# Kernel optimization log

Measured on AMD Instinct MI355X. Metric: run time of the kernel, lower is better.

## Reference

```python
"""Hybrid streaming-encoder residual block (DEPTH layers), chunk-causal.

Per layer (macaron layout, pre-RMSNorm, plain residual adds):
  h = h + 0.5 * SwiGLU_1(RMSNorm(h))
  h = h + W_out [ ChunkRelAttn(group A) || MultiScalePool(group B) ]   (parallel head groups,
        both fed by ONE combined input projection of RMSNorm(h))
  h = h + CrossAttn(RMSNorm(h), RMSNorm(mem))                          (4 heads, 256 memory tokens)
  h = h + 0.5 * SwiGLU_2(RMSNorm(h))
final RMSNorm.

Inputs:  x (BATCH, SEQ, D_MODEL) float32, mem (BATCH, 256, D_MODEL) float32, plus weights.
Output:  (BATCH, SEQ, D_MODEL).
"""
import jax, jax.numpy as jnp
from jax import lax

D_MODEL = 2048
BATCH = 16
SEQ = 2048
DEPTH = 1

CHUNK = 64
LEFT_CHUNKS = 8
BAND = (LEFT_CHUNKS + 1) * CHUNK

D_MIX = D_MODEL
D_ATTN = D_MIX // 2
ATTN_HEADS = 16
ATTN_HEAD_DIM = D_ATTN // ATTN_HEADS
REL_CLIP = 128
D_POOL = D_MIX - D_ATTN
POOL_WINDOWS = (2, 4, 8, 16)
N_POOL_GROUPS = len(POOL_WINDOWS)
POOL_GROUP_DIM = D_POOL // N_POOL_GROUPS
D_IN = 3 * D_ATTN + D_POOL

N_MEM = 256
CROSS_HEADS = 4
CROSS_HEAD_DIM = 128
D_CROSS = CROSS_HEADS * CROSS_HEAD_DIM

D_FF = ((8 * D_MODEL // 3) + 255) // 256 * 256
FFN_RES_WEIGHT = 0.5
EPS = 1e-6
NEG_INF = -1e30


def rmsnorm(x, g):
    xf = x.astype(jnp.float32)
    y = xf * lax.rsqrt(jnp.mean(xf * xf, axis=-1, keepdims=True) + EPS)
    return (y * g.astype(jnp.float32)).astype(x.dtype)


def swiglu(x, w_gate, w_up, w_down):
    return (jax.nn.silu(x @ w_gate) * (x @ w_up)) @ w_down


def chunk_rel_attention(q, k, v, rel_table):
    """q,k,v: (B, S, H, Dh). Each chunk of CHUNK queries attends to its own chunk and
    the LEFT_CHUNKS previous chunks (a BAND-long key band), plus a per-head learned bias
    indexed by the clipped relative distance (query pos - key pos)."""
    B, S, H, Dh = q.shape
    nc = S // CHUNK
    pad = LEFT_CHUNKS * CHUNK
    kp = jnp.pad(k, ((0, 0), (pad, 0), (0, 0), (0, 0)))
    vp = jnp.pad(v, ((0, 0), (pad, 0), (0, 0), (0, 0)))
    q_band = pad + jnp.arange(CHUNK)
    rel = q_band[:, None] - jnp.arange(BAND)[None, :]
    rel_idx = jnp.clip(rel, -REL_CLIP, REL_CLIP) + REL_CLIP
    bias = rel_table[:, rel_idx].astype(jnp.float32)
    scale = Dh ** -0.5
    qc = q.reshape(B, nc, CHUNK, H, Dh).transpose(1, 0, 2, 3, 4)

    def one_chunk(args):
        c, qb = args
        start = c * CHUNK
        kb = lax.dynamic_slice_in_dim(kp, start, BAND, axis=1)
        vb = lax.dynamic_slice_in_dim(vp, start, BAND, axis=1)
        s = jnp.einsum('bqhd,bkhd->bhqk', qb, kb).astype(jnp.float32) * scale + bias[None]
        valid = (start + jnp.arange(BAND)) >= pad
        s = jnp.where(valid[None, None, None, :], s, NEG_INF)
        p = jax.nn.softmax(s, axis=-1).astype(vb.dtype)
        return jnp.einsum('bhqk,bkhd->bqhd', p, vb)

    out = lax.map(one_chunk, (jnp.arange(nc), qc))
    return out.transpose(1, 0, 2, 3, 4).reshape(B, S, H * Dh)


def multiscale_pool(u, w_pool, pool_scale):
    """u: (B, S, D_POOL) split into N_POOL_GROUPS channel groups; group g takes the
    trailing mean over POOL_WINDOWS[g] frames (cumulative-sum form, fewer frames at the
    start) minus the frame itself, then a per-group linear map and per-channel scale."""
    B, S, _ = u.shape
    uf = u.astype(jnp.float32)
    cs = jnp.concatenate([jnp.zeros((B, 1, D_POOL), jnp.float32), jnp.cumsum(uf, axis=1)], axis=1)
    t = jnp.arange(S)
    diffs = []
    for g, w in enumerate(POOL_WINDOWS):
        lo = jnp.maximum(t + 1 - w, 0)
        count = (t + 1 - lo).astype(jnp.float32)
        csg = cs[..., g * POOL_GROUP_DIM:(g + 1) * POOL_GROUP_DIM]
        mean = (csg[:, 1:] - csg[:, lo]) / count[None, :, None]
        diffs.append(mean - uf[..., g * POOL_GROUP_DIM:(g + 1) * POOL_GROUP_DIM])
    d = jnp.stack(diffs, axis=2).astype(u.dtype)
    y = jnp.einsum('bsgc,gcd->bsgd', d, w_pool).reshape(B, S, D_POOL)
    return y * pool_scale


def memory_cross_attention(h, mem, w_cq, w_ckv, w_co):
    B, S, _ = h.shape
    q = (h @ w_cq).reshape(B, S, CROSS_HEADS, CROSS_HEAD_DIM)
    kv = mem @ w_ckv
    k = kv[..., :D_CROSS].reshape(B, N_MEM, CROSS_HEADS, CROSS_HEAD_DIM)
    v = kv[..., D_CROSS:].reshape(B, N_MEM, CROSS_HEADS, CROSS_HEAD_DIM)
    s = jnp.einsum('bshd,bmhd->bhsm', q, k).astype(jnp.float32) * (CROSS_HEAD_DIM ** -0.5)
    p = jax.nn.softmax(s, axis=-1).astype(v.dtype)
    o = jnp.einsum('bhsm,bmhd->bshd', p, v).reshape(B, S, D_CROSS)
    return o @ w_co


def setup_inputs(seed: int = 0) -> dict:
    key = jax.random.key(seed)
    ks = jax.random.split(key, 24)
    f32 = jnp.float32

    def w(k, shape, fan_in):
        return jax.random.normal(k, shape, f32) * (fan_in ** -0.5)

    def gain(k, shape):
        return 1.0 + 0.05 * jax.random.normal(k, shape, f32)

    L = DEPTH
    return {
        "x": jax.random.normal(ks[0], (BATCH, SEQ, D_MODEL), f32),
        "mem": jax.random.normal(ks[1], (BATCH, N_MEM, D_MODEL), f32),
        "ffn1_norm": gain(ks[2], (L, D_MODEL)),
        "ffn1_w_gate": w(ks[3], (L, D_MODEL, D_FF), D_MODEL),
        "ffn1_w_up": w(ks[4], (L, D_MODEL, D_FF), D_MODEL),
        "ffn1_w_down": w(ks[5], (L, D_FF, D_MODEL), D_FF),
        "mix_norm": gain(ks[6], (L, D_MODEL)),
        "w_in": w(ks[7], (L, D_MODEL, D_IN), D_MODEL),
        "rel_bias": 0.5 * jax.random.normal(ks[8], (L, ATTN_HEADS, 2 * REL_CLIP + 1), f32),
        "w_pool": w(ks[9], (L, N_POOL_GROUPS, POOL_GROUP_DIM, POOL_GROUP_DIM), POOL_GROUP_DIM),
        "pool_scale": gain(ks[10], (L, D_POOL)),
        "w_out": w(ks[11], (L, D_MIX, D_MODEL), D_MIX),
        "cross_norm": gain(ks[12], (L, D_MODEL)),
        "mem_norm": gain(ks[13], (L, D_MODEL)),
        "w_cq": w(ks[14], (L, D_MODEL, D_CROSS), D_MODEL),
        "w_ckv": w(ks[15], (L, D_MODEL, 2 * D_CROSS), D_MODEL),
        "w_co": w(ks[16], (L, D_CROSS, D_MODEL), D_CROSS),
        "ffn2_norm": gain(ks[17], (L, D_MODEL)),
        "ffn2_w_gate": w(ks[18], (L, D_MODEL, D_FF), D_MODEL),
        "ffn2_w_up": w(ks[19], (L, D_MODEL, D_FF), D_MODEL),
        "ffn2_w_down": w(ks[20], (L, D_FF, D_MODEL), D_FF),
        "final_norm": gain(ks[21], (D_MODEL,)),
    }


def reference(x, mem, ffn1_norm, ffn1_w_gate, ffn1_w_up, ffn1_w_down, mix_norm, w_in,
              rel_bias, w_pool, pool_scale, w_out, cross_norm, mem_norm, w_cq, w_ckv, w_co,
              ffn2_norm, ffn2_w_gate, ffn2_w_up, ffn2_w_down, final_norm):
    B, S, _ = x.shape
    h = x
    for l in range(DEPTH):
        h = h + FFN_RES_WEIGHT * swiglu(rmsnorm(h, ffn1_norm[l]), ffn1_w_gate[l], ffn1_w_up[l], ffn1_w_down[l])
        z = rmsnorm(h, mix_norm[l]) @ w_in[l]
        q = z[..., 0 * D_ATTN:1 * D_ATTN].reshape(B, S, ATTN_HEADS, ATTN_HEAD_DIM)
        k = z[..., 1 * D_ATTN:2 * D_ATTN].reshape(B, S, ATTN_HEADS, ATTN_HEAD_DIM)
        v = z[..., 2 * D_ATTN:3 * D_ATTN].reshape(B, S, ATTN_HEADS, ATTN_HEAD_DIM)
        u = z[..., 3 * D_ATTN:]
        y_attn = chunk_rel_attention(q, k, v, rel_bias[l])
        y_pool = multiscale_pool(u, w_pool[l], pool_scale[l])
        h = h + jnp.concatenate([y_attn, y_pool], axis=-1) @ w_out[l]
        h = h + memory_cross_attention(rmsnorm(h, cross_norm[l]), rmsnorm(mem, mem_norm[l]),
                                       w_cq[l], w_ckv[l], w_co[l])
        h = h + FFN_RES_WEIGHT * swiglu(rmsnorm(h, ffn2_norm[l]), ffn2_w_gate[l], ffn2_w_up[l], ffn2_w_down[l])
    return rmsnorm(h, final_norm)
```

## Files before the change

kernel.hip:

```cpp
#include <hip/hip_runtime.h>
#include <hip/hip_cooperative_groups.h>
#include <cstdio>
#include <cstdint>
namespace cg = cooperative_groups;

#define LAS __attribute__((address_space(3)))
typedef unsigned short bf16_t;
typedef short bf16x8 __attribute__((ext_vector_type(8)));
typedef float f32x4 __attribute__((ext_vector_type(4)));
typedef float f32x2 __attribute__((ext_vector_type(2)));
typedef unsigned u32x4 __attribute__((ext_vector_type(4)));
typedef unsigned u32x2 __attribute__((ext_vector_type(2)));

constexpr int BATCH = 16, SEQ = 2048, DM = 2048, MTOK = BATCH * SEQ;
constexpr int DFF = 5632, DIN = 4096, DATT = 1024, DPOOL = 1024, NMEM = 256, DCROSS = 512;
constexpr int NREL = 257;
constexpr float EPS = 1e-6f;
constexpr float LOG2E = 1.4426950408889634f;

constexpr size_t MiB = 1u << 20;
constexpr size_t WS_ROWSS = 0;
constexpr size_t WS_BAR = 896 * 1024, WS_BAR_BYTES = 16384;
constexpr size_t WS_WGU1 = 1 * MiB, WS_WD1 = 45 * MiB, WS_WIN = 67 * MiB, WS_WP = 83 * MiB, WS_WOUT = 84 * MiB, WS_WCQ = 92 * MiB,
                 WS_WCKV = 94 * MiB, WS_WCO = 98 * MiB, WS_WGU2 = 100 * MiB, WS_WD2 = 144 * MiB;
// ... 8 lines not shown
constexpr size_t WS_KC = 854 * MiB;
constexpr size_t WS_VCT = 858 * MiB;
constexpr size_t WS_KF = 862 * MiB;
constexpr size_t WS_END = 926 * MiB;

#ifndef REP_G1NULL
#define REP_G1NULL 0
#endif
#ifndef REP_SYNC
#define REP_SYNC 0
#endif
#ifndef REP_G2
#define REP_G2 0
#endif
#ifndef REP_G2NULL
#define REP_G2NULL 0
#endif
#ifndef REP_ATTC
#define REP_ATTC 0
#endif
#ifndef REP_XATT
#define REP_XATT 1
#endif
#ifndef REP_P0
#define REP_P0 1
#endif
#ifndef REP_G1
#define REP_G1 1
#endif
#ifndef REP_ATT
#define REP_ATT 1
#endif
#ifndef REP_G3
#define REP_G3 1
#endif
constexpr int LDS_BYTES = 147456;

__device__ __forceinline__ unsigned cvt_pk_bf16(float lo, float hi) { unsigned r; asm volatile("v_cvt_pk_bf16_f32 %0, %1, %2" : "=v"(r) : "v"(lo), "v"(hi)); return r; }
__device__ __forceinline__ float bf_lo(unsigned w) { return __uint_as_float(w << 16); }
__device__ __forceinline__ float bf_hi(unsigned w) { return __uint_as_float(w & 0xffff0000u); }
__device__ __forceinline__ float wave_sum(float v) {
#pragma unroll
    for (int o = 1; o < 64; o <<= 1) v += __shfl_xor(v, o);
    return v;
}

namespace pg8 {
constexpr int BM = 256, BK = 64, HALF = 128, HTB = HALF * BK * 2, STAGE_BYTES = 8 * HTB, NXCD = 8;
__host__ __device__ __forceinline__ int lds_byte(int r, int c) { const int st = (r >> 4) * 2 + (c >> 5), rr = r & 15, cc = c & 31, ob = rr * 64 + cc * 2; return st * 1024 + (ob ^ (((ob >> 9) & 1) << 5)); }
__host__ __device__ __forceinline__ void stage_rc(int b, int& R, int& C) { const int st = b / 1024, sb = b % 1024, swz = sb ^ (((sb >> 9) & 1) << 5); R = (st >> 1) * 16 + swz / 64; C = (st & 1) * 32 + (swz % 64) / 2; }
__host__ __device__ __forceinline__ int perm32(int rho) { const int n = rho >> 4, i = rho & 15; return 8 * (i >> 2) + 4 * n + (i & 3); }

struct Unit { int pm, pn; };
struct Gemm { const bf16_t* A; const bf16_t* Bt; int lda, ldb, K, a_pn_step; };

struct StaticOrder {
    int nM, nN, nwg, G, c, WGM, rev;
    __device__ void init(int M, int N, int G_, int c_, int wgm = 8, int rev_ = 0) { nM = M / BM; nN = N / BM; nwg = nM * nN; G = G_; c = c_; WGM = wgm; rev = rev_; }
    __device__ bool next(int i, Unit& u) const {
        const int nr = (nwg + G - 1) / G; if (i >= nr) return false;
        long L = (long)(rev ? nr - 1 - i : i) * G + c;
        if (L >= nwg) { if (!rev) return false; L = (long)(nr - 2 - i) * G + c; if (i + 1 >= nr) return false; }
        int wgid = (int)L; { const int q = nwg / NXCD, r = nwg % NXCD, xcd = wgid % NXCD, off = wgid / NXCD; wgid = (xcd < r ? xcd * (q + 1) : r * (q + 1) + (xcd - r) * q) + off; }
        const int nig = WGM * nN, gid = wgid / nig, fm = gid * WGM, gsz = (nM - fm) < WGM ? (nM - fm) : WGM;
        u.pm = fm + ((wgid % nig) % gsz); u.pn = (wgid % nig) / gsz; return true;
    }
};

template <int FMD> struct EpiBf {
    bf16_t* O; int ldc; int col_off; const float* rowss; const float* colscale; int t_lo, t_hi, t_rows, t_cols; bf16_t* VT; int k_lo, k_hi; bf16_t* KF;
    __device__ __forceinline__ void operator()(const f32x4 (&acc)[2][2][4][2], const Unit& u, int wr, int wc, int fr, int fq) const {
        const int row0 = u.pm * BM + wr * 64 + fr, cl = wc * 32 + 8 * fq;
        const bool tr = (u.pn >= t_lo) && (u.pn < t_hi);
        constexpr bool FM = FMD != 0;
        constexpr int FDH = FM ? FMD : 64, FKS = FDH / 32, FROWS = (FMD == 128) ? NMEM : SEQ, FNH = (FMD == 128) ? 4 : 16, FTPB = FROWS / 64;
        const bool kfm = FM && (u.pn >= k_lo) && (u.pn < k_hi);
        f32x4 cs[2][2]; float rsv[8];
#pragma unroll
        for (int bj = 0; bj < 2; ++bj)
#pragma unroll
            for (int n = 0; n < 2; ++n) cs[bj][n] = colscale ? *(const f32x4*)(colscale + u.pn * BM + bj * HALF + cl + 4 * n) : (f32x4){1.f, 1.f, 1.f, 1.f};
#pragma unroll
        for (int i = 0; i < 8; ++i) rsv[i] = rowss ? rowss[row0 + (i >> 2) * HALF + (i & 3) * 16] : 0.f;
        asm volatile("" ::: "memory");
#pragma unroll
        for (int ai = 0; ai < 2; ++ai)
#pragma unroll
            for (int m = 0; m < 4; ++m) {
                const int row = row0 + ai * HALF + m * 16;
                const float rsc = rowss ? __builtin_amdgcn_rsqf(rsv[ai * 4 + m] * (1.0f / DM) + EPS) : 1.0f;
#pragma unroll
                for (int bj = 0; bj < 2; ++bj) {
                    const f32x4 v0 = acc[ai][bj][m][0] * rsc * cs[bj][0], v1 = acc[ai][bj][m][1] * rsc * cs[bj][1];
                    u32x4 w; w.x = cvt_pk_bf16(v0[0], v0[1]); w.y = cvt_pk_bf16(v0[2], v0[3]); w.z = cvt_pk_bf16(v1[0], v1[1]); w.w = cvt_pk_bf16(v1[2], v1[3]);
                    if (FM && (kfm || tr)) {
                        const int c = (u.pn - (kfm ? k_lo : t_lo)) * BM + bj * HALF + cl, hh = c / FDH, d = c % FDH;
                        const int bb = row / FROWS, s = row % FROWS, tile = s >> 6, k = s & 63;
                        const size_t tbase = ((size_t)((bb * FNH + hh) * FTPB + tile)) * (64 * FDH);
                        if (kfm) {
                            const int kb = k >> 5, r = k & 31, mt = kb * 2 + ((r >> 2) & 1), fra = (r >> 3) * 4 + (r & 3), ks = d >> 5, fqa = (d >> 3) & 3;
                            *(u32x4*)(KF + tbase + ((mt * FKS + ks) * 64 + fqa * 16 + fra) * 8) = w;
                        } else {
                            const int dt = d >> 4, fra0 = d & 15, kb = k >> 5, fqa = (k & 31) >> 3, e8 = k & 7;
                            bf16_t* p = VT + tbase + ((dt * 2 + kb) * 64 + fqa * 16 + fra0) * 8 + e8;
                            p[0] = (bf16_t)(w.x & 0xffffu); p[8] = (bf16_t)(w.x >> 16); p[16] = (bf16_t)(w.y & 0xffffu); p[24] = (bf16_t)(w.y >> 16);
                            p[32] = (bf16_t)(w.z & 0xffffu); p[40] = (bf16_t)(w.z >> 16); p[48] = (bf16_t)(w.w & 0xffffu); p[56] = (bf16_t)(w.w >> 16);
                        }
// ... 12 lines not shown
struct EpiSwiglu {
    bf16_t* O; int ldc; const float* rowss;
    __device__ __forceinline__ void operator()(const f32x4 (&acc)[2][2][4][2], const Unit& u, int wr, int wc, int fr, int fq) const {
        const int row0 = u.pm * BM + wr * 64 + fr, cl = wc * 32 + 8 * fq;
        float rsv[8];
#pragma unroll
        for (int i = 0; i < 8; ++i) rsv[i] = rowss[row0 + (i >> 2) * HALF + (i & 3) * 16];
        asm volatile("" ::: "memory");
#pragma unroll
        for (int ai = 0; ai < 2; ++ai)
#pragma unroll
            for (int m = 0; m < 4; ++m) {
                const int row = row0 + ai * HALF + m * 16;
                const float rsc = __builtin_amdgcn_rsqf(rsv[ai * 4 + m] * (1.0f / DM) + EPS);
                const f32x4 g0 = acc[ai][0][m][0] * rsc, g1 = acc[ai][0][m][1] * rsc, u0 = acc[ai][1][m][0] * rsc, u1 = acc[ai][1][m][1] * rsc;
                u32x4 w;
                w.x = cvt_pk_bf16(silu_mul(g0[0], u0[0]), silu_mul(g0[1], u0[1])); w.y = cvt_pk_bf16(silu_mul(g0[2], u0[2]), silu_mul(g0[3], u0[3]));
                w.z = cvt_pk_bf16(silu_mul(g1[0], u1[0]), silu_mul(g1[1], u1[1])); w.w = cvt_pk_bf16(silu_mul(g1[2], u1[2]), silu_mul(g1[3], u1[3]));
                *(u32x4*)(O + (size_t)row * ldc + u.pn * HALF + cl) = w;
            }
    }
};
template <bool F32IN> struct EpiRes {
    const float* hin_f; bf16_t* hb; float* rowss_out; float alpha;
    static constexpr int DEPTH = F32IN ? 2 : 4, NV = F32IN ? 4 : 2;
    __device__ __forceinline__ void ld(f32x4 (&hv)[4], size_t off) const {
        if (F32IN) { hv[0] = *(const f32x4*)(hin_f + off); hv[1] = *(const f32x4*)(hin_f + off + 4); hv[2] = *(const f32x4*)(hin_f + off + HALF); hv[3] = *(const f32x4*)(hin_f + off + HALF + 4); }
        else { hv[0] = __builtin_bit_cast(f32x4, *(const u32x4*)(hb + off)); hv[1] = __builtin_bit_cast(f32x4, *(const u32x4*)(hb + off + HALF)); }
    }
    __device__ __forceinline__ void operator()(const f32x4 (&acc)[2][2][4][2], const Unit& u, int wr, int wc, int fr, int fq) const {
        const int row0 = u.pm * BM + wr * 64 + fr, cl = u.pn * BM + wc * 32 + 8 * fq;
        f32x4 hv[DEPTH][4];
#pragma unroll
        for (int gi = 0; gi < DEPTH; ++gi) ld(hv[gi], (size_t)(row0 + (gi >> 2) * HALF + (gi & 3) * 16) * DM + cl);
#pragma unroll
        for (int gi = 0; gi < 8; ++gi) {
            const int ai = gi >> 2, m = gi & 3, cb = gi % DEPTH;
            asm volatile("" ::: "memory");
            const int row = row0 + ai * HALF + m * 16; const size_t off = (size_t)row * DM + cl;
            float ss = 0.f;
            u32x4 wv[2];
#pragma unroll
            for (int bj = 0; bj < 2; ++bj) {
                f32x4 o0, o1;
                if (F32IN) { o0 = hv[cb][2 * bj]; o1 = hv[cb][2 * bj + 1]; }
                else { const u32x4 q = __builtin_bit_cast(u32x4, hv[cb][bj]); o0 = (f32x4){bf_lo(q.x), bf_hi(q.x), bf_lo(q.y), bf_hi(q.y)}; o1 = (f32x4){bf_lo(q.z), bf_hi(q.z), bf_lo(q.w), bf_hi(q.w)}; }
                const f32x4 h0 = o0 + acc[ai][bj][m][0] * alpha, h1 = o1 + acc[ai][bj][m][1] * alpha;
                ss += (h0[0] * h0[0] + h0[1] * h0[1]) + (h0[2] * h0[2] + h0[3] * h0[3]) + (h1[0] * h1[0] + h1[1] * h1[1]) + (h1[2] * h1[2] + h1[3] * h1[3]);
                wv[bj].x = cvt_pk_bf16(h0[0], h0[1]); wv[bj].y = cvt_pk_bf16(h0[2], h0[3]); wv[bj].z = cvt_pk_bf16(h1[0], h1[1]); wv[bj].w = cvt_pk_bf16(h1[2], h1[3]);
            }
            if (gi + DEPTH < 8) ld(hv[cb], (size_t)(row0 + ((gi + DEPTH) >> 2) * HALF + ((gi + DEPTH) & 3) * 16) * DM + cl);
            *(u32x4*)(hb + off) = wv[0]; *(u32x4*)(hb + off + HALF) = wv[1];
            ss += __shfl_xor(ss, 16); ss += __shfl_xor(ss, 32);
            if (rowss_out && fq == 0) unsafeAtomicAdd(rowss_out + row, ss);
        }
    }
};

struct EpiNull {
    __device__ __forceinline__ void operator()(const f32x4 (&acc)[2][2][4][2], const Unit& u, int wr, int wc, int fr, int fq) const {
#pragma unroll
        for (int ai = 0; ai < 2; ++ai)
#pragma unroll
            for (int bj = 0; bj < 2; ++bj)
#pragma unroll
                for (int m = 0; m < 4; ++m) asm volatile("" :: "v"(acc[ai][bj][m][0]), "v"(acc[ai][bj][m][1]));
    }
};

template <class Epi, bool ALIGN_EPI = true, int AUX_A = 0>
__device__ __forceinline__ void gemm_phase(LAS unsigned char* lds, const Gemm g, const StaticOrder& S, const Epi& E) {
    int tid_l = threadIdx.x; asm volatile("" : "+v"(tid_l));
    const int tid = tid_l, wid = __builtin_amdgcn_readfirstlane(tid >> 6), lane = tid & 63, wr = wid >> 2, wc = wid & 3, fr = lane & 15, fq = lane >> 4;
    const int K = g.K, nt = K / BK;
    unsigned voffA[2], voffB[2];
#pragma unroll
    for (int i = 0; i < 2; ++i) { int R, C; stage_rc(tid * 16 + i * 8192, R, C); const int Rb = (R & ~31) + perm32(R & 31);
        voffA[i] = (unsigned)(R * g.lda + C) * 2u; voffB[i] = (unsigned)(Rb * g.ldb + C) * 2u; }
    const size_t kstep = (size_t)(BK * 2);
    const size_t hstepA = (size_t)HALF * g.lda * 2, hstepB = (size_t)HALF * g.ldb * 2;
    const size_t tstepA = 2 * hstepA, tstepB = 2 * hstepB;
    const unsigned ldsw = (unsigned)wid * 1024u;
    const int aoff = lds_byte(wr * 64 + fr, fq * 8), boff = lds_byte(wc * 32 + fr, fq * 8);
#define PG8_SA(b, h) (((b) * 2 + (h)) * HTB)
#define PG8_SB(b, h) ((4 + (b) * 2 + (h)) * HTB)
#define PG8_STAGE_X(bufoff, gbase, voff, aux) do { _Pragma("unroll") for (int _i = 0; _i < 2; ++_i) \
        __builtin_amdgcn_global_load_lds((const unsigned*)((const char*)(gbase) + (voff)[_i]), (LAS unsigned*)(lds + (bufoff) + ldsw + _i * 8192), 16, 0, aux); } while (0)
#define PG8_STAGE(bufoff, gbase, voff) PG8_STAGE_X(bufoff, gbase, voff, 0)
#define PG8_LDA(dst, b, h) do { _Pragma("unroll") for (int m = 0; m < 4; ++m) _Pragma("unroll") for (int k = 0; k < 2; ++k) dst[m][k] = *(const LAS bf16x8*)(lds + PG8_SA(b, h) + aoff + m * 2048 + k * 1024); } while (0)
#define PG8_LDB(dst, b, h) do { _Pragma("unroll") for (int n = 0; n < 2; ++n) _Pragma("unroll") for (int k = 0; k < 2; ++k) dst[n][k] = *(const LAS bf16x8*)(lds + PG8_SB(b, h) + boff + n * 2048 + k * 1024); } while (0)
#define PG8_MMA(ai, bj, At, Bt) do { __builtin_amdgcn_s_setprio(1); _Pragma("unroll") for (int m = 0; m < 4; ++m) _Pragma("unroll") for (int n = 0; n < 2; ++n) _Pragma("unroll") for (int k = 0; k < 2; ++k) \
        acc[ai][bj][m][n] = __builtin_amdgcn_mfma_f32_16x16x32_bf16(Bt[n][k], At[m][k], acc[ai][bj][m][n], 0, 0, 0); __builtin_amdgcn_s_setprio(0); } while (0)
#define PG8_WAIT_V(n) asm volatile("s_waitcnt vmcnt(" #n ")" ::: "memory")
#define PG8_WAIT_L(n) asm volatile("s_waitcnt lgkmcnt(" #n ")" ::: "memory")
#define PG8_BAR __builtin_amdgcn_s_barrier()
#define PG8_SCHED __builtin_amdgcn_sched_barrier(0)
    Unit cur, nxt; int ui = 0;
    if (!S.next(0, cur)) return;
    f32x4 acc[2][2][4][2];
#pragma unroll
    for (int a = 0; a < 2; ++a)
#pragma unroll
        for (int b = 0; b < 2; ++b)
#pragma unroll
            for (int m = 0; m < 4; ++m)
#pragma unroll
                for (int n = 0; n < 2; ++n) acc[a][b][m][n] = (f32x4){0.f, 0.f, 0.f, 0.f};
    bf16x8 At[4][2], B0[2][2], B1[2][2];
    const char* cA = (const char*)g.A + (size_t)cur.pm * tstepA + (size_t)cur.pn * g.a_pn_step; const char* cB = (const char*)g.Bt + (size_t)cur.pn * tstepB;
    PG8_STAGE(PG8_SB(0, 0), cB, voffB); PG8_STAGE(PG8_SB(0, 1), cB + hstepB, voffB); PG8_STAGE_X(PG8_SA(0, 0), cA, voffA, AUX_A); PG8_STAGE_X(PG8_SA(0, 1), cA + hstepA, voffA, AUX_A);
    if (wr == 1) PG8_BAR;
    PG8_WAIT_V(2); PG8_BAR;
    PG8_STAGE(PG8_SB(1, 0), cB + kstep, voffB); PG8_STAGE_X(PG8_SA(1, 0), cA + kstep, voffA, AUX_A); PG8_STAGE(PG8_SB(1, 1), cB + hstepB + kstep, voffB);
    PG8_WAIT_V(6); PG8_BAR;
    for (;;) {
        const bool has_next = S.next(ui + 1, nxt);
        const char* nA = has_next ? (const char*)g.A + (size_t)nxt.pm * tstepA + (size_t)nxt.pn * g.a_pn_step : cA; const char* nB = has_next ? (const char*)g.Bt + (size_t)nxt.pn * tstepB : cB;
        for (int t = 0; t < nt; t += 2) {
            const bool last = (t == nt - 2);
            const char* a1 = cA + (size_t)(t + 1) * kstep;
            const char* a2 = last ? nA : cA + (size_t)(t + 2) * kstep; const char* b2 = last ? nB : cB + (size_t)(t + 2) * kstep;
            const char* a3 = a2 + kstep; const char* b3 = b2 + kstep;
            PG8_LDB(B0, 0, 0); PG8_LDB(B1, 0, 1); PG8_SCHED; PG8_LDA(At, 0, 0); PG8_STAGE_X(PG8_SA(1, 1), a1 + hstepA, voffA, AUX_A);
            PG8_WAIT_V(8); PG8_WAIT_L(0); PG8_BAR; PG8_MMA(0, 0, At, B0); PG8_MMA(0, 1, At, B1); PG8_BAR; PG8_SCHED;
            PG8_LDA(At, 0, 1); PG8_STAGE(PG8_SB(0, 0), b2, voffB); PG8_STAGE(PG8_SB(0, 1), b2 + hstepB, voffB); PG8_STAGE_X(PG8_SA(0, 0), a2, voffA, AUX_A);
            PG8_WAIT_V(8); PG8_WAIT_L(0); PG8_BAR; PG8_MMA(1, 0, At, B0); PG8_MMA(1, 1, At, B1); PG8_BAR; PG8_SCHED;
            PG8_LDB(B0, 1, 0); PG8_LDB(B1, 1, 1); PG8_SCHED; PG8_LDA(At, 1, 0); PG8_STAGE_X(PG8_SA(0, 1), a2 + hstepA, voffA, AUX_A);
            PG8_WAIT_V(8); PG8_WAIT_L(0); PG8_BAR; PG8_MMA(0, 0, At, B0); PG8_MMA(0, 1, At, B1); PG8_BAR; PG8_SCHED;
            PG8_LDA(At, 1, 1); PG8_STAGE(PG8_SB(1, 0), b3, voffB); PG8_STAGE(PG8_SB(1, 1), b3 + hstepB, voffB); PG8_STAGE_X(PG8_SA(1, 0), a3, voffA, AUX_A);
            PG8_WAIT_V(8); PG8_WAIT_L(0); PG8_BAR; PG8_MMA(1, 0, At, B0); PG8_MMA(1, 1, At, B1); PG8_BAR; PG8_SCHED;
        }
        if constexpr (ALIGN_EPI) { if (wr == 0) PG8_BAR; }
        E(acc, cur, wr, wc, fr, fq);
        if (!has_next) break;
#pragma unroll
        for (int a = 0; a < 2; ++a)
#pragma unroll
            for (int b = 0; b < 2; ++b)
#pragma unroll
                for (int m = 0; m < 4; ++m)
#pragma unroll
                    for (int n = 0; n < 2; ++n) acc[a][b][m][n] = (f32x4){0.f, 0.f, 0.f, 0.f};
        cur = nxt; cA = nA; cB = nB; ++ui;
        if constexpr (ALIGN_EPI) { if (wr == 1) PG8_BAR; }
    }
    PG8_WAIT_V(0);
    if constexpr (!ALIGN_EPI) { if (wr == 0) PG8_BAR; }
    PG8_BAR;
#undef PG8_SA
#undef PG8_SB
#undef PG8_STAGE
#undef PG8_STAGE_X
#undef PG8_LDA
#undef PG8_LDB
#undef PG8_MMA
#undef PG8_WAIT_V
#undef PG8_WAIT_L
#undef PG8_BAR
#undef PG8_SCHED
}
}

template <int DH, bool BIAS, int NT, bool PF, bool COAL = false, bool VDB = true>
__device__ __forceinline__ void attn_wave32(const bf16_t* __restrict__ Qp, int ldq, const bf16_t* __restrict__ Kp, int ldk, const bf16_t* __restrict__ Vp, int ldv,
                                            bf16_t* __restrict__ Op, int ldo, int ntiles, float sc, const LAS float* tab, int rel_base, int lane) {
    constexpr int KS = DH / 32, DT = DH / 16;
    asm volatile("" : "+v"(lane));
    const int fr = lane & 15, fq = lane >> 4;
    bf16x8 qf[NT][KS];
#pragma unroll
    for (int nt = 0; nt < NT; ++nt)
#pragma unroll
        for (int ks = 0; ks < KS; ++ks) qf[nt][ks] = *(const bf16x8*)(Qp + (size_t)(nt * 16 + fr) * ldq + ks * 32 + fq * 8);
    f32x4 o[DT][NT];
// ... 129 lines not shown
            __builtin_amdgcn_fence(__ATOMIC_ACQUIRE, "agent");
            asm volatile("s_waitcnt vmcnt(0)" ::: "memory");
        }
    }
    __syncthreads();
}

struct Params {
    const float* x; const float* mem;
    const float* ffn1_norm; const float* ffn1_wg; const float* ffn1_wu; const float* ffn1_wd;
    const float* mix_norm; const float* w_in; const float* rel_bias; const float* w_pool; const float* pool_scale; const float* w_out;
    const float* cross_norm; const float* mem_norm; const float* w_cq; const float* w_ckv; const float* w_co;
    const float* ffn2_norm; const float* ffn2_wg; const float* ffn2_wu; const float* ffn2_wd; const float* final_norm;
    float* out; unsigned char* ws;
};

__device__ __forceinline__ void p0_transpose_item(const float* __restrict__ W, int K, int N, bf16_t* __restrict__ WT, int mode, int row_off, const float* __restrict__ gain, LAS float* scr, int item, int lane) {
    const int nblk = N / 32, kb = item / nblk, nb = item - kb * nblk, k0 = 64 * kb, n0 = 32 * nb;
#pragma unroll 8
    for (int i = 0; i < 32; ++i) { const int kk = 2 * i + (lane >> 5); const float gk = gain ? gain[k0 + kk] : 1.0f; scr[kk * 33 + (lane & 31)] = W[(size_t)(k0 + kk) * N + n0 + (lane & 31)] * gk; }
    asm volatile("s_waitcnt lgkmcnt(0)" ::: "memory");
    const int c = lane & 7;
    const int d0 = (mode == 0) ? (row_off + n0) : ((n0 >> 7) * 256 + (n0 & 127) + (mode == 2 ? 128 : 0));
#pragma unroll
    for (int j = 0; j < 4; ++j) { const int n = (lane >> 3) + 8 * j; const LAS float* s = scr + (8 * c) * 33 + n;
        u32x4 o; o.x = cvt_pk_bf16(s[0 * 33], s[1 * 33]); o.y = cvt_pk_bf16(s[2 * 33], s[3 * 33]); o.z = cvt_pk_bf16(s[4 * 33], s[5 * 33]); o.w = cvt_pk_bf16(s[6 * 33], s[7 * 33]);
        *(u32x4*)(WT + (size_t)(d0 + n) * K + k0 + 8 * c) = o; }
    asm volatile("s_waitcnt lgkmcnt(0)" ::: "memory");
}

#define rowss ((float*)(P.ws + WS_ROWSS))
#define Wgu1 ((bf16_t*)(P.ws + WS_WGU1))
#define Wd1 ((bf16_t*)(P.ws + WS_WD1))
#define Win ((bf16_t*)(P.ws + WS_WIN))
#define Wp ((bf16_t*)(P.ws + WS_WP))
#define Wout ((bf16_t*)(P.ws + WS_WOUT))
#define Wcq ((bf16_t*)(P.ws + WS_WCQ))
#define Wckv ((bf16_t*)(P.ws + WS_WCKV))
#define Wco ((bf16_t*)(P.ws + WS_WCO))
#define Wgu2 ((bf16_t*)(P.ws + WS_WGU2))
#define Wd2 ((bf16_t*)(P.ws + WS_WD2))
#define HB ((bf16_t*)(P.ws + WS_HB))
#define ACT ((bf16_t*)(P.ws + WS_ACT))
#define Z ((bf16_t*)(P.ws + WS_Z))
#define VT ((bf16_t*)(P.ws + WS_VT))
#define Y ((bf16_t*)(P.ws + WS_Y))
#define CQ ((bf16_t*)(P.ws + WS_CQ))
#define CO ((bf16_t*)(P.ws + WS_CO))
#define DP ((bf16_t*)(P.ws + WS_DP))
#define MEMN ((bf16_t*)(P.ws + WS_MEMN))
#define KC ((bf16_t*)(P.ws + WS_KC))
#define VCT ((bf16_t*)(P.ws + WS_VCT))
#define KF ((bf16_t*)(P.ws + WS_KF))
__global__ void __launch_bounds__(512, 2) fwd_megakernel(Params P) {
    extern __shared__ __attribute__((aligned(16))) unsigned char lds_raw[];
    cg::grid_group grid = cg::this_grid();
    LAS unsigned char* lds = (LAS unsigned char*)lds_raw;
    const int tid = threadIdx.x, lane = tid & 63, wave = __builtin_amdgcn_readfirstlane(tid >> 6);
    const int G = gridDim.x, bx = blockIdx.x;
    const int gw = bx * 8 + wave, NGW = G * 8;
    volatile LAS unsigned* bst = (volatile LAS unsigned*)(lds + 131072 + 64);
    if (tid < 2) bst[tid] = 0u;
    __syncthreads();
    const XcdBarrier xbar = xcd_barrier_post((unsigned*)(P.ws + WS_BAR), bst);
#ifndef WGM_RES
#define WGM_RES 8
#endif
#ifndef REV_DOWN
#define REV_DOWN 1
#endif
#define RUN_GEMM_ON(EPI, gM, gN, gdesc, edesc, G_, c_) do { pg8::StaticOrder S_; S_.init((gM), (gN), (G_), (c_), ((gN) == DM) ? WGM_RES : 8); pg8::gemm_phase<EPI>(lds, (gdesc), S_, (edesc)); } while (0)
#define RUN_GEMM(EPI, gM, gN, gdesc, edesc) RUN_GEMM_ON(EPI, gM, gN, gdesc, edesc, G, bx)
#ifndef AUX_DOWN
#define AUX_DOWN 0
#endif
#define RUN_GEMM_NT(EPI, gM, gN, gdesc, edesc) do { pg8::StaticOrder S_; S_.init((gM), (gN), G, bx, ((gN) == DM) ? WGM_RES : 8, REV_DOWN); pg8::gemm_phase<EPI, true, AUX_DOWN>(lds, (gdesc), S_, (edesc)); } while (0)

    for (int rep_ = 0; rep_ < REP_P0; ++rep_) {
        LAS float* scr = (LAS float*)(lds + wave * 16384);
        constexpr int I_G = (DM / 64) * (DFF / 32), I_D = (DFF / 64) * (DM / 32), I_IN = (DM / 64) * (DIN / 32), I_P = (256 / 64) * (256 / 32), I_O = (DM / 64) * (DM / 32),
                      I_CQ = (DM / 64) * (DCROSS / 32), I_CKV = (DM / 64) * (2 * DCROSS / 32), I_CO = (DCROSS / 64) * (DM / 32);
        constexpr int NITEMS = 4 * I_G + 2 * I_D + I_IN + 4 * I_P + I_O + I_CQ + I_CKV + I_CO;
        for (int it = gw; it < NITEMS; it += NGW) {
            int r = it;
            if (r < I_G) { p0_transpose_item(P.ffn1_wg, DM, DFF, Wgu1, 1, 0, P.ffn1_norm, scr, r, lane); continue; } r -= I_G;
            if (r < I_G) { p0_transpose_item(P.ffn1_wu, DM, DFF, Wgu1, 2, 0, P.ffn1_norm, scr, r, lane); continue; } r -= I_G;
            if (r < I_D) { p0_transpose_item(P.ffn1_wd, DFF, DM, Wd1, 0, 0, nullptr, scr, r, lane); continue; } r -= I_D;
            if (r < I_G) { p0_transpose_item(P.ffn2_wg, DM, DFF, Wgu2, 1, 0, P.ffn2_norm, scr, r, lane); continue; } r -= I_G;
            if (r < I_G) { p0_transpose_item(P.ffn2_wu, DM, DFF, Wgu2, 2, 0, P.ffn2_norm, scr, r, lane); continue; } r -= I_G;
            if (r < I_D) { p0_transpose_item(P.ffn2_wd, DFF, DM, Wd2, 0, 0, nullptr, scr, r, lane); continue; } r -= I_D;
            if (r < I_IN) { p0_transpose_item(P.w_in, DM, DIN, Win, 0, 0, P.mix_norm, scr, r, lane); continue; } r -= I_IN;
            if (r < 4 * I_P) { const int gi = r / I_P; p0_transpose_item(P.w_pool + (size_t)gi * 65536, 256, 256, Wp, 0, gi * 256, nullptr, scr, r - gi * I_P, lane); continue; } r -= 4 * I_P;
            if (r < I_O) { p0_transpose_item(P.w_out, DM, DM, Wout, 0, 0, nullptr, scr, r, lane); continue; } r -= I_O;
            if (r < I_CQ) { p0_transpose_item(P.w_cq, DM, DCROSS, Wcq, 0, 0, P.cross_norm, scr, r, lane); continue; } r -= I_CQ;
            if (r < I_CKV) { p0_transpose_item(P.w_ckv, DM, 2 * DCROSS, Wckv, 0, 0, nullptr, scr, r, lane); continue; } r -= I_CKV;
            p0_transpose_item(P.w_co, DCROSS, DM, Wco, 0, 0, nullptr, scr, r, lane);
        }
        for (int i = bx * 512 + tid; i < 4 * MTOK; i += G * 512) rowss[MTOK + i] = 0.f;
        for (int m = gw; m < MTOK; m += NGW) {
            const f32x4* xr = (const f32x4*)(P.x + (size_t)m * DM) + lane; u32x2* o8 = (u32x2*)(HB + (size_t)m * DM) + lane; float s = 0.f;
#pragma unroll
            for (int j = 0; j < 8; ++j) { const f32x4 v = xr[64 * j]; s += (v[0] * v[0] + v[1] * v[1]) + (v[2] * v[2] + v[3] * v[3]); u32x2 w; w.x = cvt_pk_bf16(v[0], v[1]); w.y = cvt_pk_bf16(v[2], v[3]); o8[64 * j] = w; }
            s = wave_sum(s); if (lane == 0) rowss[m] = s;
        }
        for (int m = gw; m < BATCH * NMEM; m += NGW) {
            const f32x4* xr = (const f32x4*)(P.mem + (size_t)m * DM) + lane; const f32x4* gr = (const f32x4*)P.mem_norm + lane; u32x2* o8 = (u32x2*)(MEMN + (size_t)m * DM) + lane;
            f32x4 v[8]; float s = 0.f;
#pragma unroll
            for (int j = 0; j < 8; ++j) { v[j] = xr[64 * j]; s += (v[j][0] * v[j][0] + v[j][1] * v[j][1]) + (v[j][2] * v[j][2] + v[j][3] * v[j][3]); }
            const float rs = __builtin_amdgcn_rsqf(wave_sum(s) * (1.0f / DM) + EPS);
#pragma unroll
            for (int j = 0; j < 8; ++j) { const f32x4 gg = gr[64 * j]; const f32x4 y = v[j] * rs * gg; u32x2 w; w.x = cvt_pk_bf16(y[0], y[1]); w.y = cvt_pk_bf16(y[2], y[3]); o8[64 * j] = w; }
        }
    }
    grid.sync();
    for (int rep_ = 0; rep_ < REP_G1; ++rep_)
    RUN_GEMM(pg8::EpiSwiglu, MTOK, 2 * DFF, (pg8::Gemm{HB, Wgu1, DM, DM, DM, 0}), (pg8::EpiSwiglu{ACT, DFF, rowss}));
    for (int rep_ = 0; rep_ < REP_G1NULL; ++rep_)
    RUN_GEMM(pg8::EpiNull, MTOK, 2 * DFF, (pg8::Gemm{HB, Wgu1, DM, DM, DM, 0}), (pg8::EpiNull{}));
    for (int rep_ = 0; rep_ < REP_SYNC; ++rep_) grid.sync();
    xcd_barrier(xbar);
    for (int rep_ = 0; rep_ < REP_G2NULL; ++rep_)
    RUN_GEMM(pg8::EpiNull, MTOK, DM, (pg8::Gemm{ACT, Wd1, DFF, DFF, DFF, 0}), (pg8::EpiNull{}));
    for (int rep_ = 0; rep_ < REP_G2; ++rep_)
    RUN_GEMM(pg8::EpiRes<true>, MTOK, DM, (pg8::Gemm{ACT, Wd1, DFF, DFF, DFF, 0}), (pg8::EpiRes<true>{P.x, HB, nullptr, 0.5f}));
    RUN_GEMM_NT(pg8::EpiRes<true>, MTOK, DM, (pg8::Gemm{ACT, Wd1, DFF, DFF, DFF, 0}), (pg8::EpiRes<true>{P.x, HB, rowss + 1 * MTOK, 0.5f}));
    xcd_barrier(xbar);
    for (int rep_ = 0; rep_ < REP_G3; ++rep_)
    RUN_GEMM(pg8::EpiBf<64>, MTOK, DIN, (pg8::Gemm{HB, Win, DM, DM, DM, 0}), (pg8::EpiBf<64>{Z, DIN, 0, rowss + 1 * MTOK, nullptr, 8, 12, SEQ, DATT, VT, 4, 8, KF}));
    xcd_barrier(xbar);
    for (int rep_ = 0; rep_ < REP_ATT; ++rep_) {
        for (int task = gw; task < (MTOK / 64) * 4; task += NGW) {
            const int gi = task & 3, rt = task >> 2, sub = lane >> 5, cgi = lane & 31, w = 2 << gi;
            const int t0 = rt * 64 + sub * 32, tpos = t0 & (SEQ - 1);
            const bf16_t* up = Z + (size_t)t0 * DIN + 3 * DATT + gi * 256 + cgi * 8;
            bf16_t* dp = DP + (size_t)t0 * DPOOL + gi * 256 + cgi * 8;
            float sum[8];
#pragma unroll
            for (int e = 0; e < 8; ++e) sum[e] = 0.f;
            for (int i = 1; i < w; ++i) if (tpos - i >= 0) { const u32x4 v = *(const u32x4*)(up - (size_t)i * DIN);
                sum[0] += bf_lo(v.x); sum[1] += bf_hi(v.x); sum[2] += bf_lo(v.y); sum[3] += bf_hi(v.y); sum[4] += bf_lo(v.z); sum[5] += bf_hi(v.z); sum[6] += bf_lo(v.w); sum[7] += bf_hi(v.w); }
#pragma nounroll
            for (int r0 = 0; r0 < 32; r0 += 8) {
                u32x4 cv[8], ov[8];
#pragma unroll
                for (int j = 0; j < 8; ++j) cv[j] = *(const u32x4*)(up + (size_t)(r0 + j) * DIN);
#pragma unroll
                for (int j = 0; j < 8; ++j) { const int rr = r0 + j - w + 1; ov[j] = (tpos + rr >= 0) ? *(const u32x4*)(up + (ptrdiff_t)rr * DIN) : (u32x4){0u, 0u, 0u, 0u}; }
#pragma unroll
                for (int j = 0; j < 8; ++j) {
                    const u32x4 v = cv[j], q = ov[j];
                    const float cur[8] = {bf_lo(v.x), bf_hi(v.x), bf_lo(v.y), bf_hi(v.y), bf_lo(v.z), bf_hi(v.z), bf_lo(v.w), bf_hi(v.w)};
                    const float old[8] = {bf_lo(q.x), bf_hi(q.x), bf_lo(q.y), bf_hi(q.y), bf_lo(q.z), bf_hi(q.z), bf_lo(q.w), bf_hi(q.w)};
                    const int have = tpos + r0 + j + 1; const float inv = 1.0f / (float)(have < w ? have : w);
                    float d[8];
#pragma unroll
                    for (int e = 0; e < 8; ++e) { sum[e] += cur[e]; d[e] = sum[e] * inv - cur[e]; sum[e] -= old[e]; }
                    u32x4 o; o.x = cvt_pk_bf16(d[0], d[1]); o.y = cvt_pk_bf16(d[2], d[3]); o.z = cvt_pk_bf16(d[4], d[5]); o.w = cvt_pk_bf16(d[6], d[7]);
                    *(u32x4*)(dp + (size_t)(r0 + j) * DPOOL) = o;
                }
            }
        }
        LAS float* tab = (LAS float*)lds;
        for (int bh = bx; bh < BATCH * 16; bh += G) {
            const int b = bh >> 4, h = bh & 15;
            __syncthreads();
            for (int i = tid; i < 704; i += 512) { int rel = i - 63; rel = rel < -128 ? -128 : (rel > 128 ? 128 : rel); tab[i] = P.rel_bias[h * NREL + rel + 128] * LOG2E; }
            __syncthreads();
#pragma nounroll
            for (int i = 0; i < 8; ++i) {
                const int c = i * 4 + (wave >> 1), half = wave & 1, j0 = c < 8 ? 8 - c : 0, kstart = (c - 8 + j0) * 64;
                const size_t qrow = (size_t)b * SEQ + c * 64 + half * 32;
#ifndef NO_ATT5
                attn_wave32<64, true, 2, true, true>(Z + qrow * DIN + h * 64, DIN, KF + ((size_t)(b * 16 + h) * SEQ + kstart) * 64, 0,
                                      VT + ((size_t)(b * 16 + h) * SEQ + kstart) * 64, 0, Y + qrow * DM + h * 64, DM, 9 - j0, 0.125f * LOG2E, tab, half * 32 + (8 - j0) * 64, lane);
#endif
            }
        }
        __syncthreads();
    }
    xcd_barrier(xbar);
    if (G >= 128 && bx < 64) {
        RUN_GEMM_ON(pg8::EpiBf<128>, BATCH * NMEM, 2 * DCROSS, (pg8::Gemm{MEMN, Wckv, DM, DM, DM, 0}), (pg8::EpiBf<128>{KC, DCROSS, 0, nullptr, nullptr, 2, 4, NMEM, DCROSS, VCT, 0, 2, KC}), 64, bx);
    } else if (G >= 128) {
        RUN_GEMM_ON(pg8::EpiBf<0>, MTOK, DPOOL, (pg8::Gemm{DP, Wp, DPOOL, 256, 256, 512}), (pg8::EpiBf<0>{Y, DM, DATT, nullptr, P.pool_scale, 0, 0, 1, 1, nullptr, 0, 0, nullptr}), G - 64, bx - 64);
    } else {
        RUN_GEMM(pg8::EpiBf<128>, BATCH * NMEM, 2 * DCROSS, (pg8::Gemm{MEMN, Wckv, DM, DM, DM, 0}), (pg8::EpiBf<128>{KC, DCROSS, 0, nullptr, nullptr, 2, 4, NMEM, DCROSS, VCT, 0, 2, KC}));
        RUN_GEMM(pg8::EpiBf<0>, MTOK, DPOOL, (pg8::Gemm{DP, Wp, DPOOL, 256, 256, 512}), (pg8::EpiBf<0>{Y, DM, DATT, nullptr, P.pool_scale, 0, 0, 1, 1, nullptr, 0, 0, nullptr}));
    }
    xcd_barrier(xbar);
    RUN_GEMM(pg8::EpiRes<false>, MTOK, DM, (pg8::Gemm{Y, Wout, DM, DM, DM, 0}), (pg8::EpiRes<false>{nullptr, HB, rowss + 2 * MTOK, 1.0f}));
    xcd_barrier(xbar);
    RUN_GEMM(pg8::EpiBf<0>, MTOK, DCROSS, (pg8::Gemm{HB, Wcq, DM, DM, DM, 0}), (pg8::EpiBf<0>{CQ, DCROSS, 0, rowss + 2 * MTOK, nullptr, 0, 0, 1, 1, nullptr, 0, 0, nullptr}));
    xcd_barrier(xbar);
    for (int rep_ = 0; rep_ < REP_XATT; ++rep_) {
        for (int it = bx; it < BATCH * 16; it += G) {
            const int b = it >> 4, sub = it & 15;
#pragma nounroll
            for (int r = 0; r < 4; ++r) {
                const int wu = r * 8 + wave, head = wu & 3, qblk = wu >> 2;
                const size_t qrow = (size_t)b * SEQ + sub * 128 + qblk * 16;
#ifndef NO_ATT9
                attn_wave32<128, false, 1, true, true, false>(CQ + qrow * DCROSS + head * 128, DCROSS, KC + (size_t)(b * 4 + head) * NMEM * 128, 0,
                                        VCT + (size_t)(b * 4 + head) * NMEM * 128, 0, CO + qrow * DCROSS + head * 128, DCROSS, 4, 0.08838834764831845f * LOG2E, nullptr, 0, lane);
#endif
            }
        }
    }
    xcd_barrier(xbar);
    RUN_GEMM(pg8::EpiRes<false>, MTOK, DM, (pg8::Gemm{CO, Wco, DCROSS, DCROSS, DCROSS, 0}), (pg8::EpiRes<false>{nullptr, HB, rowss + 3 * MTOK, 1.0f}));
    xcd_barrier(xbar);
    RUN_GEMM(pg8::EpiSwiglu, MTOK, 2 * DFF, (pg8::Gemm{HB, Wgu2, DM, DM, DM, 0}), (pg8::EpiSwiglu{ACT, DFF, rowss + 3 * MTOK}));
    xcd_barrier(xbar);
    RUN_GEMM_NT(pg8::EpiRes<false>, MTOK, DM, (pg8::Gemm{ACT, Wd2, DFF, DFF, DFF, 0}), (pg8::EpiRes<false>{nullptr, HB, rowss + 4 * MTOK, 0.5f}));
    xcd_barrier(xbar);
    {
        const float* rs4 = rowss + 4 * MTOK;
        for (int m = gw; m < MTOK; m += NGW) {
            const u32x2* hr = (const u32x2*)(HB + (size_t)m * DM) + lane; f32x4* xr = (f32x4*)(P.out + (size_t)m * DM) + lane; const f32x4* gr = (const f32x4*)P.final_norm + lane;
            const float rs = __builtin_amdgcn_rsqf(rs4[m] * (1.0f / DM) + EPS);
#pragma unroll
            for (int j = 0; j < 8; ++j) { const u32x2 q = hr[64 * j]; const f32x4 v = (f32x4){bf_lo(q.x), bf_hi(q.x), bf_lo(q.y), bf_hi(q.y)}; xr[64 * j] = v * rs * gr[64 * j]; }
        }
    }
#undef RUN_GEMM
#undef RUN_GEMM_ON
#undef RUN_GEMM_NT
}

// ... 26 lines not shown
```

Measured before the change: 5.461 ms.

## Overlap late-layer weight conversion with the chunk attention phase

The weight transpose/convert work is split into an early set (FFN1, w_in, pool, cross-KV) done in the prologue and a late set (FFN2, w_out, w_cq, w_co). The late set now runs inside the attention phase: on each block's first head, half the waves convert weights while the other half run attention, then the two halves swap. This takes part of the serial prologue off the critical path, but it shares LDS scratch with the bias table and slows that first attention pass. It also adds configurable k-block strides to the GEMM descriptor and uses an explicit relaxed agent-scope atomic for the row sum-of-squares.

```diff
diff --git a/kernel.hip b/kernel.hip
--- a/kernel.hip
+++ b/kernel.hip
@@ -84,7 +84,7 @@
 __host__ __device__ __forceinline__ int perm32(int rho) { const int n = rho >> 4, i = rho & 15; return 8 * (i >> 2) + 4 * n + (i & 3); }
 
 struct Unit { int pm, pn; };
-struct Gemm { const bf16_t* A; const bf16_t* Bt; int lda, ldb, K, a_pn_step; };
+struct Gemm { const bf16_t* A; const bf16_t* Bt; int lda, ldb, K, a_pn_step; size_t kblkA = 256, kblkB = 256; };
 
 struct StaticOrder {
     int nM, nN, nwg, G, c, WGM, rev;
@@ -203,7 +203,7 @@
             if (gi + DEPTH < 8) ld(hv[cb], (size_t)(row0 + ((gi + DEPTH) >> 2) * HALF + ((gi + DEPTH) & 3) * 16) * DM + cl);
             *(u32x4*)(hb + off) = wv[0]; *(u32x4*)(hb + off + HALF) = wv[1];
             ss += __shfl_xor(ss, 16); ss += __shfl_xor(ss, 32);
-            if (rowss_out && fq == 0) unsafeAtomicAdd(rowss_out + row, ss);
+            if (rowss_out && fq == 0) __hip_atomic_fetch_add(rowss_out + row, ss, __ATOMIC_RELAXED, __HIP_MEMORY_SCOPE_AGENT);
         }
     }
 };
@@ -269,8 +269,9 @@
         const char* nA = has_next ? (const char*)g.A + (size_t)nxt.pm * tstepA + (size_t)nxt.pn * g.a_pn_step : cA; const char* nB = has_next ? (const char*)g.Bt + (size_t)nxt.pn * tstepB : cB;
         for (int t = 0; t < nt; t += 2) {
             const bool last = (t == nt - 2);
-            const char* a1 = cA + (size_t)(t + 1) * kstep;
-            const char* a2 = last ? nA : cA + (size_t)(t + 2) * kstep; const char* b2 = last ? nB : cB + (size_t)(t + 2) * kstep;
+            const size_t kbi = (size_t)(t >> 1);
+            const char* a1 = cA + kbi * g.kblkA + kstep;
+            const char* a2 = last ? nA : cA + (kbi + 1) * g.kblkA; const char* b2 = last ? nB : cB + (kbi + 1) * g.kblkB;
             const char* a3 = a2 + kstep; const char* b3 = b2 + kstep;
             PG8_LDB(B0, 0, 0); PG8_LDB(B1, 0, 1); PG8_SCHED; PG8_LDA(At, 0, 0); PG8_STAGE_X(PG8_SA(1, 1), a1 + hstepA, voffA, AUX_A);
             PG8_WAIT_V(8); PG8_WAIT_L(0); PG8_BAR; PG8_MMA(0, 0, At, B0); PG8_MMA(0, 1, At, B1); PG8_BAR; PG8_SCHED;
@@ -506,6 +507,22 @@
 #define KC ((bf16_t*)(P.ws + WS_KC))
 #define VCT ((bf16_t*)(P.ws + WS_VCT))
 #define KF ((bf16_t*)(P.ws + WS_KF))
+constexpr int I_G = (DM / 64) * (DFF / 32), I_D = (DFF / 64) * (DM / 32), I_IN = (DM / 64) * (DIN / 32), I_P = (256 / 64) * (256 / 32), I_O = (DM / 64) * (DM / 32),
+              I_CQ = (DM / 64) * (DCROSS / 32), I_CKV = (DM / 64) * (2 * DCROSS / 32), I_CO = (DCROSS / 64) * (DM / 32);
+constexpr int N_EARLY = 2 * I_G + I_D + I_IN + 4 * I_P + I_CKV, NITEMS = N_EARLY + 2 * I_G + I_D + I_O + I_CQ + I_CO;
+#define CONVERT_ITEM(it_, lane) do { int r = (it_); \
+        if (r < I_G) { p0_transpose_item(P.ffn1_wg, DM, DFF, Wgu1, 1, 0, P.ffn1_norm, scr, r, lane); break; } r -= I_G; \
+        if (r < I_G) { p0_transpose_item(P.ffn1_wu, DM, DFF, Wgu1, 2, 0, P.ffn1_norm, scr, r, lane); break; } r -= I_G; \
+        if (r < I_D) { p0_transpose_item(P.ffn1_wd, DFF, DM, Wd1, 0, 0, nullptr, scr, r, lane); break; } r -= I_D; \
+        if (r < I_IN) { p0_transpose_item(P.w_in, DM, DIN, Win, 0, 0, P.mix_norm, scr, r, lane); break; } r -= I_IN; \
+        if (r < 4 * I_P) { const int gi = r / I_P; p0_transpose_item(P.w_pool + (size_t)gi * 65536, 256, 256, Wp, 0, gi * 256, nullptr, scr, r - gi * I_P, lane); break; } r -= 4 * I_P; \
+        if (r < I_CKV) { p0_transpose_item(P.w_ckv, DM, 2 * DCROSS, Wckv, 0, 0, nullptr, scr, r, lane); break; } r -= I_CKV; \
+        if (r < I_G) { p0_transpose_item(P.ffn2_wg, DM, DFF, Wgu2, 1, 0, P.ffn2_norm, scr, r, lane); break; } r -= I_G; \
+        if (r < I_G) { p0_transpose_item(P.ffn2_wu, DM, DFF, Wgu2, 2, 0, P.ffn2_norm, scr, r, lane); break; } r -= I_G; \
+        if (r < I_D) { p0_transpose_item(P.ffn2_wd, DFF, DM, Wd2, 0, 0, nullptr, scr, r, lane); break; } r -= I_D; \
+        if (r < I_O) { p0_transpose_item(P.w_out, DM, DM, Wout, 0, 0, nullptr, scr, r, lane); break; } r -= I_O; \
+        if (r < I_CQ) { p0_transpose_item(P.w_cq, DM, DCROSS, Wcq, 0, 0, P.cross_norm, scr, r, lane); break; } r -= I_CQ; \
+        p0_transpose_item(P.w_co, DCROSS, DM, Wco, 0, 0, nullptr, scr, r, lane); } while (0)
 __global__ void __launch_bounds__(512, 2) fwd_megakernel(Params P) {
     extern __shared__ __attribute__((aligned(16))) unsigned char lds_raw[];
     cg::grid_group grid = cg::this_grid();
@@ -532,24 +549,7 @@
 
     for (int rep_ = 0; rep_ < REP_P0; ++rep_) {
         LAS float* scr = (LAS float*)(lds + wave * 16384);
-        constexpr int I_G = (DM / 64) * (DFF / 32), I_D = (DFF / 64) * (DM / 32), I_IN = (DM / 64) * (DIN / 32), I_P = (256 / 64) * (256 / 32), I_O = (DM / 64) * (DM / 32),
-                      I_CQ = (DM / 64) * (DCROSS / 32), I_CKV = (DM / 64) * (2 * DCROSS / 32), I_CO = (DCROSS / 64) * (DM / 32);
-        constexpr int NITEMS = 4 * I_G + 2 * I_D + I_IN + 4 * I_P + I_O + I_CQ + I_CKV + I_CO;
-        for (int it = gw; it < NITEMS; it += NGW) {
-            int r = it;
-            if (r < I_G) { p0_transpose_item(P.ffn1_wg, DM, DFF, Wgu1, 1, 0, P.ffn1_norm, scr, r, lane); continue; } r -= I_G;
-            if (r < I_G) { p0_transpose_item(P.ffn1_wu, DM, DFF, Wgu1, 2, 0, P.ffn1_norm, scr, r, lane); continue; } r -= I_G;
-            if (r < I_D) { p0_transpose_item(P.ffn1_wd, DFF, DM, Wd1, 0, 0, nullptr, scr, r, lane); continue; } r -= I_D;
-            if (r < I_G) { p0_transpose_item(P.ffn2_wg, DM, DFF, Wgu2, 1, 0, P.ffn2_norm, scr, r, lane); continue; } r -= I_G;
-            if (r < I_G) { p0_transpose_item(P.ffn2_wu, DM, DFF, Wgu2, 2, 0, P.ffn2_norm, scr, r, lane); continue; } r -= I_G;
-            if (r < I_D) { p0_transpose_item(P.ffn2_wd, DFF, DM, Wd2, 0, 0, nullptr, scr, r, lane); continue; } r -= I_D;
-            if (r < I_IN) { p0_transpose_item(P.w_in, DM, DIN, Win, 0, 0, P.mix_norm, scr, r, lane); continue; } r -= I_IN;
-            if (r < 4 * I_P) { const int gi = r / I_P; p0_transpose_item(P.w_pool + (size_t)gi * 65536, 256, 256, Wp, 0, gi * 256, nullptr, scr, r - gi * I_P, lane); continue; } r -= 4 * I_P;
-            if (r < I_O) { p0_transpose_item(P.w_out, DM, DM, Wout, 0, 0, nullptr, scr, r, lane); continue; } r -= I_O;
-            if (r < I_CQ) { p0_transpose_item(P.w_cq, DM, DCROSS, Wcq, 0, 0, P.cross_norm, scr, r, lane); continue; } r -= I_CQ;
-            if (r < I_CKV) { p0_transpose_item(P.w_ckv, DM, 2 * DCROSS, Wckv, 0, 0, nullptr, scr, r, lane); continue; } r -= I_CKV;
-            p0_transpose_item(P.w_co, DCROSS, DM, Wco, 0, 0, nullptr, scr, r, lane);
-        }
+        for (int it = gw; it < N_EARLY; it += NGW) CONVERT_ITEM(it, lane);
         for (int i = bx * 512 + tid; i < 4 * MTOK; i += G * 512) rowss[MTOK + i] = 0.f;
         for (int m = gw; m < MTOK; m += NGW) {
             const f32x4* xr = (const f32x4*)(P.x + (size_t)m * DM) + lane; u32x2* o8 = (u32x2*)(HB + (size_t)m * DM) + lane; float s = 0.f;
@@ -575,7 +575,7 @@
     for (int rep_ = 0; rep_ < REP_SYNC; ++rep_) grid.sync();
     xcd_barrier(xbar);
     for (int rep_ = 0; rep_ < REP_G2NULL; ++rep_)
-    RUN_GEMM(pg8::EpiNull, MTOK, DM, (pg8::Gemm{ACT, Wd1, DFF, DFF, DFF, 0}), (pg8::EpiNull{}));
+    RUN_GEMM(pg8::EpiNull, MTOK, DM, (pg8::Gemm{ACT, Wd1, 128, 128, DFF, 0, (size_t)0, (size_t)DM * 256}), (pg8::EpiNull{}));
     for (int rep_ = 0; rep_ < REP_G2; ++rep_)
     RUN_GEMM(pg8::EpiRes<true>, MTOK, DM, (pg8::Gemm{ACT, Wd1, DFF, DFF, DFF, 0}), (pg8::EpiRes<true>{P.x, HB, nullptr, 0.5f}));
     RUN_GEMM_NT(pg8::EpiRes<true>, MTOK, DM, (pg8::Gemm{ACT, Wd1, DFF, DFF, DFF, 0}), (pg8::EpiRes<true>{P.x, HB, rowss + 1 * MTOK, 0.5f}));
@@ -621,14 +621,26 @@
             __syncthreads();
             for (int i = tid; i < 704; i += 512) { int rel = i - 63; rel = rel < -128 ? -128 : (rel > 128 ? 128 : rel); tab[i] = P.rel_bias[h * NREL + rel + 128] * LOG2E; }
             __syncthreads();
+            const bool first = (bh == bx);
 #pragma nounroll
-            for (int i = 0; i < 8; ++i) {
-                const int c = i * 4 + (wave >> 1), half = wave & 1, j0 = c < 8 ? 8 - c : 0, kstart = (c - 8 + j0) * 64;
-                const size_t qrow = (size_t)b * SEQ + c * 64 + half * 32;
-#ifndef NO_ATT5
-                attn_wave32<64, true, 2, true, true>(Z + qrow * DIN + h * 64, DIN, KF + ((size_t)(b * 16 + h) * SEQ + kstart) * 64, 0,
-                                      VT + ((size_t)(b * 16 + h) * SEQ + kstart) * 64, 0, Y + qrow * DM + h * 64, DM, 9 - j0, 0.125f * LOG2E, tab, half * 32 + (8 - j0) * 64, lane);
-#endif
+            for (int stage = 0; stage < 2; ++stage) {
+                const bool do_att = first ? ((((wave >> 2) & 1) == stage)) : (stage == 0);
+                if (do_att) {
+#pragma nounroll
+                    for (int i = 0; i < 8; ++i) {
+                        const int c = i * 4 + (wave >> 1), half = wave & 1, j0 = c < 8 ? 8 - c : 0, kstart = (c - 8 + j0) * 64;
+                        const size_t qrow = (size_t)b * SEQ + c * 64 + half * 32;
+                        attn_wave32<64, true, 2, true, true>(Z + qrow * DIN + h * 64, DIN, KF + ((size_t)(b * 16 + h) * SEQ + kstart) * 64, 0,
+                                              VT + ((size_t)(b * 16 + h) * SEQ + kstart) * 64, 0, Y + qrow * DM + h * 64, DM, 9 - j0, 0.125f * LOG2E, tab, half * 32 + (8 - j0) * 64, lane);
+                    }
+                } else if (first) {
+                    int ln = threadIdx.x & 63; asm volatile("" : "+v"(ln));
+                    LAS float* scr2 = (LAS float*)(lds + 4096 + wave * 8448);
+#define scr scr2
+#pragma nounroll
+                    for (int it = N_EARLY + gw; it < NITEMS; it += NGW) CONVERT_ITEM(it, ln);
+#undef scr
+                }
             }
         }
         __syncthreads();
```

Measured after the change: 5.443 ms. No clear change (-0.3%).
